# Optimization experiments

Measured on AMD Instinct MI355X. Metric: run time of the kernel, lower is better.

The kernel has to match this reference:

```python
import math
import numpy as np
import jax
import jax.numpy as jnp
from jax import lax

D_MODEL = 1024
BATCH = 4
SEQ = 4096
DEPTH = 2

HEAD_DIM = 64
ROT_DIM = HEAD_DIM // 4
ROPE_THETA = 500000.0
RMS_EPS = 1e-6
MASK_VALUE = -1e30

A_HEADS = 4
A_VDIM = 2 * HEAD_DIM
A_QBLOCK = 128
A_WIDTH = A_HEADS * A_VDIM

B_PATTERNS = ((128, 1), (512, 4), (2048, 16))
B_GROUPS = 3
B_HEADS = 4
B_BAND = 64
B_WIDTH = B_HEADS * HEAD_DIM

GRID_W = 64
C_HEADS = 4
NA_KH = 8
NA_KW = 16
NA_QB = 16
NA_KSPAN = 2 * NA_KW
C_WIDTH = C_HEADS * HEAD_DIM

N_BRANCHES = 3
BR_WIDTH = A_WIDTH + B_WIDTH + C_WIDTH
A_QK_COLS = A_HEADS * 2 * HEAD_DIM
B_COLS = B_GROUPS * B_HEADS * HEAD_DIM
IN_SPLITS = (A_QK_COLS, A_QK_COLS, A_WIDTH, B_COLS, B_COLS, B_COLS, C_WIDTH, C_WIDTH, C_WIDTH, BR_WIDTH, N_BRANCHES * D_MODEL)
IN_COLS = 2 * A_QK_COLS + A_WIDTH + 3 * B_COLS + 3 * C_WIDTH + BR_WIDTH + N_BRANCHES * D_MODEL


def rms_norm(x, gain):
    xf = x.astype(jnp.float32)
    y = xf * lax.rsqrt(jnp.mean(xf * xf, axis=-1, keepdims=True) + RMS_EPS)
    return (y * gain.astype(jnp.float32)).astype(x.dtype)


def rope_tables(positions):
    inv = np.float32(ROPE_THETA) ** (-np.arange(0, ROT_DIM, 2, dtype=np.float32) / np.float32(ROT_DIM))
    ang = positions.astype(jnp.float32)[..., None] * jnp.asarray(inv, dtype=jnp.float32)
    return jnp.cos(ang), jnp.sin(ang)


def apply_partial_rope(t, cos, sin):
    shp = cos.shape[:2] + (1,) * (t.ndim - 3) + cos.shape[-1:]
    cos = cos.reshape(shp).astype(t.dtype)
    sin = sin.reshape(shp).astype(t.dtype)
    half = ROT_DIM // 2
    t1, t2, rest = t[..., :half], t[..., half:ROT_DIM], t[..., ROT_DIM:]
    return jnp.concatenate([t1 * cos - t2 * sin, t2 * cos + t1 * sin, rest], axis=-1)


def split_cols(t, sizes):
    idx, acc = [], 0
    for s in sizes[:-1]:
        acc += s
        idx.append(acc)
    return jnp.split(t, idx, axis=-1)


def diff_attention(q, k, v, lam, lambda_init, subln_gain):
    bn, s_len = q.shape[:2]
    nq = s_len // A_QBLOCK
    scale = HEAD_DIM ** -0.5
    qb = jnp.moveaxis(q.reshape(bn, nq, A_QBLOCK, A_HEADS, 2, HEAD_DIM), 1, 0)

    def one_block(qi):
        s = jnp.einsum('bqhcd,bkhcd->bhcqk', qi, k).astype(jnp.float32) * scale
        p = jax.nn.softmax(s, axis=-1)
        a = (p[:, :, 0] - lam * p[:, :, 1]).astype(v.dtype)
        return jnp.einsum('bhqk,bkhe->bqhe', a, v)

    o = lax.map(one_block, qb)
    o = jnp.moveaxis(o, 0, 1).reshape(bn, s_len, A_HEADS, A_VDIM)
    o = rms_norm(o, subln_gain) * (1.0 - lambda_init)
    return o.reshape(bn, s_len, A_WIDTH)


def dilated_group(q, k, v, dilation, radius):
    bn, s_len, h, dh = q.shape
    L = s_len // dilation

    def to_sub(t):
        return jnp.moveaxis(t.reshape(bn, L, dilation, h, dh), 2, 1)

    qs, ks, vs = to_sub(q), to_sub(k), to_sub(v)
    nb = -(-L // B_BAND)
    lp = nb * B_BAND
    qb = jnp.pad(qs, ((0, 0), (0, 0), (0, lp - L), (0, 0), (0, 0))).reshape(bn, dilation, nb, B_BAND, h, dh)
    pad_kv = ((0, 0), (0, 0), (B_BAND, lp - L + B_BAND), (0, 0), (0, 0))
    kp = jnp.pad(ks, pad_kv).reshape(bn, dilation, nb + 2, B_BAND, h, dh)
    vp = jnp.pad(vs, pad_kv).reshape(bn, dilation, nb + 2, B_BAND, h, dh)
    kw = jnp.concatenate([kp[:, :, :-2], kp[:, :, 1:-1], kp[:, :, 2:]], axis=3)
    vw = jnp.concatenate([vp[:, :, :-2], vp[:, :, 1:-1], vp[:, :, 2:]], axis=3)
    s = jnp.einsum('bmnqhd,bmnkhd->bmnhqk', qb, kw).astype(jnp.float32) * (HEAD_DIM ** -0.5)
    qi = np.arange(nb)[:, None, None] * B_BAND + np.arange(B_BAND)[None, :, None]
    kj = np.arange(nb)[:, None, None] * B_BAND + np.arange(3 * B_BAND)[None, None, :] - B_BAND
    valid = (np.abs(kj - qi) <= radius) & (kj >= 0) & (kj < L)
    s = jnp.where(valid[None, None, :, None], s, MASK_VALUE)
    m = jnp.max(s, axis=-1, keepdims=True)
    e = jnp.exp(s - m)
    den = jnp.sum(e, axis=-1, keepdims=True)
    o = jnp.einsum('bmnhqk,bmnkhd->bmnqhd', (e / den).astype(v.dtype), vw)
    lse = jnp.moveaxis((m + jnp.log(den))[..., 0], 3, 4)
    o = o.reshape(bn, dilation, lp, h, dh)[:, :, :L]
    o = jnp.moveaxis(o, 1, 2).reshape(bn, s_len, h, dh)
    lse = lse.reshape(bn, dilation, lp, h)[:, :, :L]
    lse = jnp.moveaxis(lse, 1, 2).reshape(bn, s_len, h)
    return o, lse


def dilated_mixture(q, k, v):
    outs, lses = [], []
    for g, (window, dilation) in enumerate(B_PATTERNS):
        o, lse = dilated_group(q[:, :, g], k[:, :, g], v[:, :, g], dilation, (window // 2) // dilation)
        outs.append(o)
        lses.append(lse)
    alpha = jax.nn.softmax(jnp.stack(lses, axis=0), axis=0)
    o = jnp.einsum('gbsh,gbshd->bshd', alpha.astype(outs[0].dtype), jnp.stack(outs, axis=0))
    bn, s_len = q.shape[:2]
    return o.reshape(bn, s_len, B_WIDTH)


def neighborhood_attention(q, k, v, rpb):
    bn, s_len, h, dh = q.shape
    rows = s_len // GRID_W
    kh = min(NA_KH, rows)
    ncb = GRID_W // NA_QB
    r_idx = np.arange(rows)
    row_start = np.clip(r_idx - kh // 2, 0, rows - kh)
    row_idx = row_start[:, None] + np.arange(kh)[None, :]
    blk_start = np.clip(np.arange(ncb) * NA_QB - NA_KW // 2, 0, GRID_W - NA_KSPAN)
    col_idx = blk_start[:, None] + np.arange(NA_KSPAN)[None, :]
    qcol = np.arange(ncb)[:, None] * NA_QB + np.arange(NA_QB)[None, :]
    col_start = np.clip(qcol - NA_KW // 2, 0, GRID_W - NA_KW)
    col_valid = (col_idx[:, None, :] >= col_start[..., None]) & (col_idx[:, None, :] < col_start[..., None] + NA_KW)
    mask = np.broadcast_to(col_valid[:, :, None, :], (ncb, NA_QB, kh, NA_KSPAN)).reshape(ncb, NA_QB, kh * NA_KSPAN)

    def gather_kv(t):
        g = t.reshape(bn, rows, GRID_W, h, dh)[:, row_idx]
        g = g[:, :, :, col_idx]
        g = jnp.moveaxis(g, 3, 2)
        return g.reshape(bn, rows, ncb, kh * NA_KSPAN, h, dh)

    kg, vg = gather_kv(k), gather_kv(v)
    qb = q.reshape(bn, rows, ncb, NA_QB, h, dh)
    s = jnp.einsum('brnqhd,brnkhd->brnhqk', qb, kg).astype(jnp.float32) * (HEAD_DIM ** -0.5)
    dr_i = row_idx - r_idx[:, None] + (NA_KH - 1)
    dc_i = np.clip(col_idx[:, None, :] - qcol[..., None] + (NA_KW - 1), 0, 2 * NA_KW - 2)
    bias = rpb[:, dr_i[:, None, None, :, None], dc_i[None, :, :, None, :]]
    bias = jnp.transpose(bias, (1, 2, 0, 3, 4, 5)).reshape(rows, ncb, h, NA_QB, kh * NA_KSPAN)
    s = jnp.where(mask[None, None, :, None], s + bias.astype(jnp.float32), MASK_VALUE)
    p = jax.nn.softmax(s, axis=-1).astype(v.dtype)
    o = jnp.einsum('brnhqk,brnkhd->brnqhd', p, vg)
    return o.reshape(bn, s_len, C_WIDTH)


def hybrid_layer(x, c_act, cos, sin, layer, norm_gain, w_ada, b_ada, w_in, diff_lambda, diff_subln_gain, na_rpb, w_branch, w_out):
    bn, s_len, _ = x.shape
    shift, scale, gate = jnp.split(c_act @ w_ada + b_ada, 3, axis=-1)
    h = rms_norm(x, norm_gain) * (1.0 + scale[:, None]) + shift[:, None]
    proj = h @ w_in
    a_q, a_k, a_v, b_q, b_k, b_v, c_q, c_k, c_v, z, g = split_cols(proj, IN_SPLITS)

    a_q = apply_partial_rope(a_q.reshape(bn, s_len, A_HEADS, 2, HEAD_DIM), cos, sin)
    a_k = apply_partial_rope(a_k.reshape(bn, s_len, A_HEADS, 2, HEAD_DIM), cos, sin)
    a_v = a_v.reshape(bn, s_len, A_HEADS, A_VDIM)
    lambda_init = 0.8 - 0.6 * math.exp(-0.3 * layer)
    lq1, lk1, lq2, lk2 = diff_lambda.astype(jnp.float32)
    lam = jnp.exp(jnp.sum(lq1 * lk1)) - jnp.exp(jnp.sum(lq2 * lk2)) + lambda_init
    y_a = diff_attention(a_q, a_k, a_v, lam, lambda_init, diff_subln_gain)

    b_q = apply_partial_rope(b_q.reshape(bn, s_len, B_GROUPS, B_HEADS, HEAD_DIM), cos, sin)
    b_k = apply_partial_rope(b_k.reshape(bn, s_len, B_GROUPS, B_HEADS, HEAD_DIM), cos, sin)
    b_v = b_v.reshape(bn, s_len, B_GROUPS, B_HEADS, HEAD_DIM)
    y_b = dilated_mixture(b_q, b_k, b_v)

    y_c = neighborhood_attention(c_q.reshape(bn, s_len, C_HEADS, HEAD_DIM), c_k.reshape(bn, s_len, C_HEADS, HEAD_DIM), c_v.reshape(bn, s_len, C_HEADS, HEAD_DIM), na_rpb)

    y = jnp.concatenate([y_a, y_b, y_c], axis=-1) * jax.nn.silu(z)
    gates = jax.nn.sigmoid(g.reshape(bn, s_len, N_BRANCHES, D_MODEL))
    bounds = ((0, A_WIDTH), (A_WIDTH, A_WIDTH + B_WIDTH), (A_WIDTH + B_WIDTH, BR_WIDTH))
    merged = gates[:, :, 0] * (y[..., bounds[0][0]:bounds[0][1]] @ w_branch[bounds[0][0]:bounds[0][1]])
    merged = merged + gates[:, :, 1] * (y[..., bounds[1][0]:bounds[1][1]] @ w_branch[bounds[1][0]:bounds[1][1]])
    merged = merged + gates[:, :, 2] * (y[..., bounds[2][0]:bounds[2][1]] @ w_branch[bounds[2][0]:bounds[2][1]])
    out = merged @ w_out
    return x + gate[:, None] * out


def setup_inputs(seed: int = 0) -> dict:
    key = jax.random.key(seed)
    ks = jax.random.split(key, 13)
    f32 = jnp.float32
    nrm = jax.random.normal
# ... rest of the reference not shown
```

## Files before the change

### kernel.hip

```cpp
#include <hip/hip_runtime.h>
#include <hip/hip_cooperative_groups.h>
#include <cstdio>
#include <cstdint>
namespace cg = cooperative_groups;

#ifndef MK_MULTI
#define MK_MULTI 0
#endif

typedef unsigned short bf16_t;
typedef short bf16x8 __attribute__((ext_vector_type(8)));
typedef short s16x4 __attribute__((ext_vector_type(4)));
typedef float f32x4 __attribute__((ext_vector_type(4)));
typedef float f32x2 __attribute__((ext_vector_type(2)));
typedef float f32x16 __attribute__((ext_vector_type(16)));
typedef unsigned u32x4 __attribute__((ext_vector_type(4)));
typedef unsigned u32x2 __attribute__((ext_vector_type(2)));
#define DEV __device__ __forceinline__

constexpr int T = 16384, SEQ = 4096, DM = 1024, NB = 4;
constexpr int IN_COLS = 8704;
constexpr float RMS_EPS = 1e-6f;
constexpr float SCALE = 0.125f;

// ... 485 lines not shown
            w[2] = cvtpk(bflo(old[2]) + bflo(g[2]) * v1[0], bfhi(old[2]) + bfhi(g[2]) * v1[1]);
            w[3] = cvtpk(bflo(old[3]) + bflo(g[3]) * v1[2], bfhi(old[3]) + bfhi(g[3]) * v1[3]);
            *(u32x4*)(M + (size_t)row * 1024 + col) = w;
          }
        }
    });
}

DEV void phase_out(const Params& p, int layer, const float* __restrict__ xin) {
  const char* M = p.ws + OFF_H;
  const char* W = p.ws + OFF_WOUT + (size_t)layer * 1024 * 2048;
  const float* mod = (const float*)(p.ws + OFF_MOD) + (size_t)layer * 4 * 3072 + 2048;
  float* out = p.out;
  __syncthreads();
  gemm_stream([&](int i, GUnit& u) -> bool {
      int pm, pn; if (!gemm_next(i, 64, 4, pm, pn)) return false;
      u.a = M + (size_t)pm * 256 * 2048; u.b = W + (size_t)pn * 256 * 2048; u.nt = 16; u.pm = pm; u.pn = pn; u.s = 0; return true; },
    [&](f32x4 (&acc)[2][2][4][2], const GUnit& u, int wr, int wc, int fr, int fq) {
      const int b = u.pm >> 4;
#pragma unroll
      for (int bj = 0; bj < 2; ++bj) {
        const int col = u.pn * 256 + bj * 128 + wc * 32 + fq * 8;
        const f32x4 g0 = *(const f32x4*)(mod + b * 3072 + col), g1 = *(const f32x4*)(mod + b * 3072 + col + 4);
#pragma unroll
        for (int ai = 0; ai < 2; ++ai)
#pragma unroll
          for (int m = 0; m < 4; ++m) {
            const int row = u.pm * 256 + ai * 128 + wr * 64 + m * 16 + fr;
            const f32x4 x0 = *(const f32x4*)(xin + (size_t)row * 1024 + col), x1 = *(const f32x4*)(xin + (size_t)row * 1024 + col + 4);
            *(f32x4*)(out + (size_t)row * 1024 + col) = x0 + g0 * acc[ai][bj][m][0];
            *(f32x4*)(out + (size_t)row * 1024 + col + 4) = x1 + g1 * acc[ai][bj][m][1];
          }
      }
    });
  __syncthreads();
  if (layer == 0) cvt_win_layer(p, 1);
}

#define KSWZ_A(row, colB) ((row) * 256 + ((colB) ^ (((row) & 7) << 4)))
#define KSWZ_S(row, colB) ((row) * 128 + ((colB) ^ ((((row) >> 1) & 7) << 4)))
template <int DV> DEV int v_st(int k, int c) { const int kk = (k & ~0xC) | ((k & 4) << 1) | ((k & 8) >> 1); return ((kk >> 3) * (DV / 32) + (c >> 5)) * 512 + ((kk & 7) * 32 + (c & 31)) * 2; }
DEV int v_rd_base(int lane) { return ((lane & 3) << 3) | (((lane >> 2) & 3) << 6) | (((lane >> 4) & 1) << 5) | (((lane >> 5) & 1) << 8); }
template <int OFF> DEV s16x4 tr_read(int vb) { s16x4 r; asm volatile("ds_read_b64_tr_b16 %0, %1 offset:%2" : "=&v"(r) : "v"(vb), "i"(OFF) : "memory"); return r; }
template <int DV, int D0> DEV void pv_one(f32x16& od, int vb, bf16x8 pa0, bf16x8 pa1, bf16x8 pa2, bf16x8 pa3) {
  constexpr int KS = (DV / 32) * 1024, HF = (DV / 32) * 512;
  const s16x4 l0 = tr_read<D0 * 512 + 0 * KS>(vb), h0 = tr_read<D0 * 512 + 0 * KS + HF>(vb), l1 = tr_read<D0 * 512 + 1 * KS>(vb), h1 = tr_read<D0 * 512 + 1 * KS + HF>(vb);
  const s16x4 l2 = tr_read<D0 * 512 + 2 * KS>(vb), h2 = tr_read<D0 * 512 + 2 * KS + HF>(vb), l3 = tr_read<D0 * 512 + 3 * KS>(vb), h3 = tr_read<D0 * 512 + 3 * KS + HF>(vb);
  asm volatile("s_waitcnt lgkmcnt(0)" ::: "memory"); __builtin_amdgcn_sched_barrier(0);
#define PK(L, H) (bf16x8){L[0], L[1], L[2], L[3], H[0], H[1], H[2], H[3]}
  od = __builtin_amdgcn_mfma_f32_32x32x16_bf16(pa0, PK(l0, h0), od, 0, 0, 0);
  od = __builtin_amdgcn_mfma_f32_32x32x16_bf16(pa1, PK(l1, h1), od, 0, 0, 0);
  od = __builtin_amdgcn_mfma_f32_32x32x16_bf16(pa2, PK(l2, h2), od, 0, 0, 0);
  od = __builtin_amdgcn_mfma_f32_32x32x16_bf16(pa3, PK(l3, h3), od, 0, 0, 0);
#undef PK
}

template <int MODE>
DEV void attn_unit(const Params& p, int layer, int u) {
  constexpr int DV = (MODE == 0) ? 128 : 64, ND = DV / 32;
  constexpr int TB = (MODE == 0) ? 16384 : 8192;
  constexpr float C = SCALE * 1.4426950408889634f;
  constexpr float THRRAW = 8.0f / SCALE;
  const int tid = ltid(), wid = tid >> 6, lane = tid & 63, r32 = lane & 31, hi = lane >> 5;
  char* V_lds = smem; char* K_lds = smem + 2 * TB;
  float* wsc = (float*)(smem + 131072) + wid * 64; float* li_l = wsc; float* al_l = wsc + 32;
  float* rpb_l = (float*)(smem + 131072 + 2048);

  int b = 0, h = 0, NT = 0, tfirst = 0;
  int g = 0, rr = 1, mres = 0, blk = 0, Lsub = 0;
  int r0 = 0, row_lo = 0, qrow = 0, qcol = 0, rs = 0, cs = 0;
  const bf16_t *Qp, *Kb, *Vb; int ldkv;
  int qtok;
  int coff = 0;
  if (MODE == 0) {
    const int pair = ((u & 7) << 1) | (u >> 8), qb = (u >> 3) & 31; b = pair >> 2; h = pair & 3;
    const int g4 = wid >> 1, cm = wid & 1; coff = cm * 64;
    qtok = b * SEQ + qb * 128 + g4 * 32 + r32;
    Qp = (const bf16_t*)(p.ws + OFF_AQK) + (size_t)qtok * 1024 + h * 128 + cm * 64;
    Kb = (const bf16_t*)(p.ws + OFF_AQK) + 512 + h * 128; Vb = (const bf16_t*)(p.ws + OFF_AV) + h * 128; ldkv = 0;
    NT = 64; tfirst = 0;
  } else if (MODE == 1) {
    b = u / 192; int rem = u % 192; h = rem / 48; rem %= 48; g = rem / 16; const int uu = rem % 16;
    rr = (g == 0) ? 1 : (g == 1 ? 4 : 16); Lsub = SEQ / rr; mres = uu % rr; blk = uu / rr;
    const int qn = blk * 256 + wid * 32 + r32;
    qtok = b * SEQ + qn * rr + mres;
    Qp = (const bf16_t*)(p.ws + OFF_BQ) + (size_t)qtok * 768 + g * 256 + h * 64;
    Kb = (const bf16_t*)(p.ws + OFF_BK) + g * 256 + h * 64; Vb = (const bf16_t*)(p.ws + OFF_BV) + g * 256 + h * 64; ldkv = 768;
    tfirst = (blk == 0) ? 1 : 0; int tl = (Lsub - (blk * 256 - 64)) / 64 - 1; if (tl > 5) tl = 5; NT = tl + 1;
  } else {
    b = u >> 6; h = (u >> 4) & 3; r0 = (u & 15) * 4;
    qrow = r0 + (wid >> 1); qcol = (wid & 1) * 32 + r32;
    qtok = b * SEQ + qrow * 64 + qcol;
    Qp = (const bf16_t*)(p.ws + OFF_C) + (size_t)qtok * 768 + h * 64;
    Kb = (const bf16_t*)(p.ws + OFF_C) + 256 + h * 64; Vb = (const bf16_t*)(p.ws + OFF_C) + 512 + h * 64; ldkv = 768;
    row_lo = r0 - 4; if (row_lo < 0) row_lo = 0; if (row_lo > 56) row_lo = 56;
    int rl3 = r0 + 3 - 4; if (rl3 < 0) rl3 = 0; if (rl3 > 56) rl3 = 56;
    NT = rl3 + 8 - row_lo; tfirst = 0;
    rs = qrow - 4; if (rs < 0) rs = 0; if (rs > 56) rs = 56;
    cs = qcol - 8; if (cs < 0) cs = 0; if (cs > 48) cs = 48;
    const float* rp = p.rpb + ((size_t)layer * 4 + h) * 465;
    if (tid < 465) rpb_l[tid] = rp[tid] * (1.0f / SCALE);
  }
  (void)ldkv;

  bf16x8 qr[4];
#pragma unroll
  for (int d0 = 0; d0 < 4; ++d0) qr[d0] = *(const bf16x8*)(Qp + d0 * 16 + hi * 8);

  bf16x8 st0, st1, st2, st3;
  auto key_tok = [&](int t, int i) -> int {
    if (MODE == 0) return b * SEQ + t * 64 + i;
    if (MODE == 1) return b * SEQ + (blk * 256 - 64 + 64 * t + i) * rr + mres;
    return b * SEQ + (row_lo + t) * 64 + i;
  };
  auto sload = [&](int t) {
    if (MODE == 0) {
      const int sr = tid >> 4, sc = (tid & 15) * 8;
      const size_t k0 = (size_t)key_tok(t, sr), k1 = (size_t)key_tok(t, 32 + sr);
      st0 = *(const bf16x8*)(Vb + k0 * 512 + sc); st1 = *(const bf16x8*)(Vb + k1 * 512 + sc);
      st2 = *(const bf16x8*)(Kb + k0 * 1024 + sc); st3 = *(const bf16x8*)(Kb + k1 * 1024 + sc);
    } else {
      const int sr = tid >> 3, sc = (tid & 7) * 8;
      const size_t k0 = (size_t)key_tok(t, sr);
      st0 = *(const bf16x8*)(Vb + k0 * 768 + sc); st2 = *(const bf16x8*)(Kb + k0 * 768 + sc);
    }
  };
  auto swrite = [&](int buf) {
    if (MODE == 0) {
      const int sr = tid >> 4, sc = (tid & 15) * 8;
      *(bf16x8*)(V_lds + buf * TB + v_st<128>(sr, sc)) = st0; *(bf16x8*)(V_lds + buf * TB + v_st<128>(32 + sr, sc)) = st1;
      *(bf16x8*)(K_lds + buf * TB + KSWZ_A(sr, sc * 2)) = st2; *(bf16x8*)(K_lds + buf * TB + KSWZ_A(32 + sr, sc * 2)) = st3;
    } else {
      const int sr = tid >> 3, sc = (tid & 7) * 8;
      *(bf16x8*)(V_lds + buf * TB + v_st<64>(sr, sc)) = st0;
      *(bf16x8*)(K_lds + buf * TB + KSWZ_S(sr, sc * 2)) = st2;
    }
  };

  float m_reg = -1e30f, l_reg = 0.f;
  f32x16 o[ND];
#pragma unroll
  for (int d = 0; d < ND; ++d) o[d] = f32x16{};
  const int vb0 = (int)(uintptr_t)V_lds + v_rd_base(lane);

  sload(tfirst); swrite(0);
  __syncthreads();
  for (int t = tfirst, it = 0; t < NT; ++t, ++it) {
    const int buf = it & 1;
    const bool more = (t + 1 < NT);
    if (more) sload(t + 1);
    bool active = true;
    if (MODE == 1) { const int tn0 = blk * 256 - 64 + 64 * t, qa = blk * 256 + wid * 32; active = (tn0 + 63 >= qa - 64) && (tn0 <= qa + 31 + 64); }
    if (MODE == 2) { const int kr = row_lo + t; active = (kr >= rs) && (kr < rs + 8); }
    if (active) {
      f32x16 p0 = f32x16{}, p1 = f32x16{};
      const char* Kt = K_lds + buf * TB;
#pragma unroll
      for (int d0 = 0; d0 < 4; ++d0) {
        const int cb = (coff + d0 * 16 + hi * 8) * 2;
        bf16x8 b0, b1;
        if (MODE == 0) { b0 = *(const bf16x8*)(Kt + KSWZ_A(r32, cb)); b1 = *(const bf16x8*)(Kt + KSWZ_A(32 + r32, cb)); }
        else { b0 = *(const bf16x8*)(Kt + KSWZ_S(r32, cb)); b1 = *(const bf16x8*)(Kt + KSWZ_S(32 + r32, cb)); }
        p0 = __builtin_amdgcn_mfma_f32_32x32x16_bf16(b0, qr[d0], p0, 0, 0, 0);
        p1 = __builtin_amdgcn_mfma_f32_32x32x16_bf16(b1, qr[d0], p1, 0, 0, 0);
      }
      if (MODE == 1) {
        const int tn0 = blk * 256 - 64 + 64 * t, qn = blk * 256 + wid * 32 + r32;
#pragma unroll
        for (int r = 0; r < 16; ++r) {
          const int d0k = tn0 + crow(r, hi) - qn, d1k = d0k + 32;
          if (d0k > 64 || d0k < -64) p0[r] = -INFINITY;
          if (d1k > 64 || d1k < -64) p1[r] = -INFINITY;
        }
      }
      if (MODE == 2) {
        const int kr = row_lo + t; const int rb = (kr - qrow + 7) * 31;
#pragma unroll
        for (int r = 0; r < 16; ++r) {
          const int kc0 = crow(r, hi), kc1 = kc0 + 32;
          int dc0 = kc0 - qcol + 15, dc1 = kc1 - qcol + 15;
          dc0 = dc0 < 0 ? 0 : (dc0 > 30 ? 30 : dc0); dc1 = dc1 < 0 ? 0 : (dc1 > 30 ? 30 : dc1);
          const float b0 = rpb_l[rb + dc0], b1 = rpb_l[rb + dc1];
          p0[r] = (kc0 >= cs && kc0 < cs + 16) ? p0[r] + b0 : -INFINITY;
          p1[r] = (kc1 >= cs && kc1 < cs + 16) ? p1[r] + b1 : -INFINITY;
        }
      }
      float pmax = p0[0];
#pragma unroll
      for (int r = 1; r < 16; ++r) pmax = fmaxf(pmax, p0[r]);
#pragma unroll
      for (int r = 0; r < 16; ++r) pmax = fmaxf(pmax, p1[r]);
      { auto sw = __builtin_amdgcn_permlane32_swap(__float_as_uint(pmax), __float_as_uint(pmax), false, false);
        pmax = fmaxf(__uint_as_float(sw[0]), __uint_as_float(sw[1])); }
      float mn, alpha;
      if (__all(pmax - m_reg <= THRRAW)) { mn = m_reg; alpha = 1.f; }
      else { mn = fmaxf(m_reg, pmax); alpha = __builtin_amdgcn_exp2f((m_reg - mn) * C); m_reg = mn; }
      const float mnC = -mn * C;
      float ps = 0.f;
#pragma unroll
      for (int r = 0; r < 16; ++r) { p0[r] = __builtin_amdgcn_exp2f(fmaf(p0[r], C, mnC)); ps += p0[r]; }
#pragma unroll
      for (int r = 0; r < 16; ++r) { p1[r] = __builtin_amdgcn_exp2f(fmaf(p1[r], C, mnC)); ps += p1[r]; }
      { auto sw = __builtin_amdgcn_permlane32_swap(__float_as_uint(ps), __float_as_uint(ps), false, false);
        ps = __uint_as_float(sw[0]) + __uint_as_float(sw[1]); }
      l_reg = l_reg * alpha + ps;
      bf16x8 pa0, pa1, pa2, pa3;
#define PK4(P, BASE, OUT) do { unsigned a0 = cvtpk(P[BASE + 0], P[BASE + 1]), a1 = cvtpk(P[BASE + 2], P[BASE + 3]); \
    unsigned b0_ = cvtpk(P[BASE + 4], P[BASE + 5]), b1_ = cvtpk(P[BASE + 6], P[BASE + 7]); \
    auto r0_ = __builtin_amdgcn_permlane32_swap(a0, b0_, false, false); auto r1_ = __builtin_amdgcn_permlane32_swap(a1, b1_, false, false); \
    u32x4 w_ = {r0_[0], r1_[0], r0_[1], r1_[1]}; OUT = *reinterpret_cast<bf16x8*>(&w_); } while (0)
      PK4(p0, 0, pa0); PK4(p0, 8, pa1); PK4(p1, 0, pa2); PK4(p1, 8, pa3);
#undef PK4
      if (__any(alpha < 1.f)) {
        if (hi == 0) al_l[r32] = alpha;
        asm volatile("s_waitcnt lgkmcnt(0)" ::: "memory");
        float af[16];
#pragma unroll
        for (int r = 0; r < 16; ++r) af[r] = al_l[crow(r, hi)];
#pragma unroll
        for (int d = 0; d < ND; ++d)
#pragma unroll
          for (int r = 0; r < 16; ++r) o[d][r] *= af[r];
      }
      const int vb = vb0 + buf * TB;
      pv_one<DV, 0>(o[0], vb, pa0, pa1, pa2, pa3);
      pv_one<DV, 1>(o[1], vb, pa0, pa1, pa2, pa3);
      if (DV == 128) { pv_one<DV, 2>(o[ND - 2], vb, pa0, pa1, pa2, pa3); pv_one<DV, 3>(o[ND - 1], vb, pa0, pa1, pa2, pa3); }
    }
    if (more) swrite(buf ^ 1);
    __syncthreads();
  }

  if (hi == 0) li_l[r32] = l_reg;
  asm volatile("s_waitcnt lgkmcnt(0)" ::: "memory");
  float rli[16];
#pragma unroll
  for (int r = 0; r < 16; ++r) rli[r] = 1.0f / li_l[crow(r, hi)];
  const int qtok0 = __shfl(qtok, 0);
  if (MODE == 0) {
    const int g4 = wid >> 1, cm = wid & 1;
    float* X = (float*)smem + g4 * 4096;
    const float lam = ((const float*)(p.ws + OFF_LAM))[layer];
    if (cm == 1) {
#pragma unroll
      for (int d = 0; d < ND; ++d)
#pragma unroll
        for (int r = 0; r < 16; ++r) X[crow(r, hi) * 128 + d * 32 + r32] = -lam * o[d][r] * rli[r];
    }
    __syncthreads();
    if (cm == 0) {
      float ss[16];
#pragma unroll
      for (int r = 0; r < 16; ++r) ss[r] = 0.f;
#pragma unroll
      for (int d = 0; d < ND; ++d)
#pragma unroll
        for (int r = 0; r < 16; ++r) { const float dv = o[d][r] * rli[r] + X[crow(r, hi) * 128 + d * 32 + r32]; o[d][r] = dv; ss[r] += dv * dv; }
#pragma unroll
      for (int r = 0; r < 16; ++r) {
        float s = ss[r];
        s += __shfl_xor(s, 1); s += __shfl_xor(s, 2); s += __shfl_xor(s, 4); s += __shfl_xor(s, 8); s += __shfl_xor(s, 16);
        const float li = 0.8f - 0.6f * __expf(-0.3f * (float)layer);
        ss[r] = rsqrtf(s * (1.0f / 128.0f) + RMS_EPS) * (1.0f - li);
      }
      const bf16_t* Z = (const bf16_t*)(p.ws + OFF_Z); bf16_t* Y = (bf16_t*)(p.ws + OFF_Y);
#pragma unroll
      for (int d = 0; d < ND; ++d) {
        const float gn = p.subln[layer * 128 + d * 32 + r32];
#pragma unroll
        for (int r = 0; r < 16; ++r) {
          const size_t idx = (size_t)(qtok0 + crow(r, hi)) * 1024 + h * 128 + d * 32 + r32;
          const float y = o[d][r] * ss[r] * gn * siluf(bf2f(Z[idx]));
          Y[idx] = (bf16_t)(cvtpk(y, y) & 0xffffu);
        }
      }
    }
  } else if (MODE == 1) {
    bf16_t* OB = (bf16_t*)(p.ws + OFF_BQ);
    float* LSE = (float*)(p.ws + OFF_LSE);
    const int tokw = b * SEQ + (blk * 256 + wid * 32) * rr + mres;
#pragma unroll
    for (int d = 0; d < ND; ++d)
#pragma unroll
      for (int r = 0; r < 16; ++r) {
        const size_t idx = (size_t)(tokw + crow(r, hi) * rr) * 768 + g * 256 + h * 64 + d * 32 + r32;
        const float y = o[d][r] * rli[r];
        OB[idx] = (bf16_t)(cvtpk(y, y) & 0xffffu);
      }
    if (hi == 0) LSE[((size_t)g * T + qtok) * 4 + h] = m_reg * SCALE + __logf(l_reg);
  } else {
    const bf16_t* Z = (const bf16_t*)(p.ws + OFF_Z); bf16_t* Y = (bf16_t*)(p.ws + OFF_Y);
#pragma unroll
    for (int d = 0; d < ND; ++d)
#pragma unroll
      for (int r = 0; r < 16; ++r) {
        const size_t idx = (size_t)(qtok0 + crow(r, hi)) * 1024 + 768 + h * 64 + d * 32 + r32;
        const float y = o[d][r] * rli[r] * siluf(bf2f(Z[idx]));
        Y[idx] = (bf16_t)(cvtpk(y, y) & 0xffffu);
      }
  }
  __syncthreads();
}

DEV void phase_attn(const Params& p, int layer) {
  for (int u = blockIdx.x; u < 512; u += gridDim.x) attn_unit<0>(p, layer, u);
  for (int u = blockIdx.x; u < 768; u += gridDim.x) attn_unit<1>(p, layer, u);
  for (int u = blockIdx.x; u < 256; u += gridDim.x) attn_unit<2>(p, layer, u);
}

__global__ void __launch_bounds__(512, 1) mk_forward(Params p) {
  cg::grid_group grid = cg::this_grid();
  unsigned* bar = (unsigned*)(p.ws + OFF_BAR);
  volatile LAS unsigned* st = (volatile LAS unsigned*)(LAS unsigned*)(smem + 131072 + 3968);
  if (threadIdx.x == 0) { st[0] = 0u; st[1] = 0u; }
  if (blockIdx.x == 0) for (int i = threadIdx.x; i < XCD_BAR_WORDS; i += 512) __hip_atomic_store(bar + i, 0u, __ATOMIC_RELAXED, __HIP_MEMORY_SCOPE_AGENT);
  phase0(p);
  grid.sync();
  XcdBarrier xb = xcd_barrier_post(bar, st);
#pragma unroll 1
  for (int layer = 0; layer < 2; ++layer) {
    const float* xin = layer == 0 ? p.x : p.out;
    phase_norm(p, layer, xin);
    xcd_barrier(xb);
    phase_inproj(p);
    xcd_barrier(xb);
    phase_attn(p, layer);
    xcd_barrier(xb);
    phase_gates(p);
    xcd_barrier(xb);
    phase_merge(p, layer);
    xcd_barrier(xb);
    phase_out(p, layer, xin);
    xcd_barrier(xb);
  }
  phase_final(p);
}

extern "C" void kernel_launch(void* const* d_in, const int* in_sizes, int n_in, void* d_out, int out_size, void* d_ws, size_t ws_size, hipStream_t stream) {
  static int grid_blocks = 0;
  if (ws_size < WS_NEED) { fprintf(stderr, "kernel_launch: workspace too small: %zu < %zu\n", ws_size, WS_NEED); return; }
  if (!grid_blocks) {
    int dev = 0, cus = 0, per_cu = 0;
    hipGetDevice(&dev);
    hipDeviceGetAttribute(&cus, hipDeviceAttributeMultiprocessorCount, dev);
    if (hipFuncSetAttribute((const void*)mk_forward, hipFuncAttributeMaxDynamicSharedMemorySize, LDS_BYTES) != hipSuccess) { fprintf(stderr, "kernel_launch: LDS attribute failed\n"); return; }
    hipOccupancyMaxActiveBlocksPerMultiprocessor(&per_cu, mk_forward, 512, LDS_BYTES);
    if (per_cu < 1) { fprintf(stderr, "kernel_launch: occupancy 0\n"); return; }
    grid_blocks = cus;
  }
  Params p{};
  p.x = (const float*)d_in[0]; p.c = (const float*)d_in[1]; p.pos = (const int*)d_in[2]; p.norm_gain = (const float*)d_in[3];
  p.w_ada = (const float*)d_in[4]; p.b_ada = (const float*)d_in[5]; p.w_in = (const float*)d_in[6]; p.diff_lambda = (const float*)d_in[7];
  p.subln = (const float*)d_in[8]; p.rpb = (const float*)d_in[9]; p.w_branch = (const float*)d_in[10]; p.w_out = (const float*)d_in[11];
  p.final_gain = (const float*)d_in[12]; p.out = (float*)d_out; p.ws = (char*)d_ws;
  void* args[] = {&p};
  hipError_t e = hipLaunchCooperativeKernel((void*)mk_forward, dim3(grid_blocks), dim3(512), args, LDS_BYTES, stream);
  if (e != hipSuccess) fprintf(stderr, "cooperative launch failed: %s (grid %d)\n", hipGetErrorString(e), grid_blocks);
}
```

Before: 1.763 ms.

## Add software-pipelined differential-attention unit overlapping QK^T, softmax and PV

Replaces the generic branch-A attention unit with a dedicated routine. It double-buffers K/V tiles in LDS and splits the online softmax into partial and finish halves, so the QK^T MFMAs for one tile interleave with the exp and PV work of the previous tile. It also skips the rescale when the running max grows by less than a threshold. This aims to hide MFMA and exp latency and cut rescale work, at the cost of more registers and more complex scheduling barriers.

```diff
diff --git a/kernel.hip b/kernel.hip
--- a/kernel.hip
+++ b/kernel.hip
@@ -811,8 +811,155 @@
   __syncthreads();
 }
 
+DEV void smA_partial(f32x16& p0, f32x16& p1, float& m_reg, float& alpha) {
+  constexpr float C = SCALE * 1.4426950408889634f; constexpr float THRRAW = 8.0f / SCALE;
+  float pmax = p0[0];
+#pragma unroll
+  for (int r = 1; r < 16; ++r) pmax = fmaxf(pmax, p0[r]);
+#pragma unroll
+  for (int r = 0; r < 16; ++r) pmax = fmaxf(pmax, p1[r]);
+  { auto sw = __builtin_amdgcn_permlane32_swap(__float_as_uint(pmax), __float_as_uint(pmax), false, false);
+    pmax = fmaxf(__uint_as_float(sw[0]), __uint_as_float(sw[1])); }
+  float mn;
+  if (__builtin_expect(__all(pmax - m_reg <= THRRAW), 1)) { mn = m_reg; alpha = 1.f; }
+  else { mn = fmaxf(m_reg, pmax); alpha = __builtin_amdgcn_exp2f((m_reg - mn) * C); m_reg = mn; }
+  const float mnC = -mn * C;
+#pragma unroll
+  for (int r = 0; r < 16; ++r) p0[r] = fmaf(p0[r], C, mnC);
+#pragma unroll
+  for (int r = 0; r < 16; ++r) p1[r] = fmaf(p1[r], C, mnC);
+#pragma unroll
+  for (int r = 0; r < 16; ++r) p0[r] = __builtin_amdgcn_exp2f(p0[r]);
+}
+DEV void smA_finish(f32x16& p0, f32x16& p1, float alpha, float& l_reg, bf16x8& pa0, bf16x8& pa1, bf16x8& pa2, bf16x8& pa3) {
+#pragma unroll
+  for (int r = 0; r < 16; ++r) p1[r] = __builtin_amdgcn_exp2f(p1[r]);
+  float ps = 0.f;
+#pragma unroll
+  for (int r = 0; r < 16; ++r) ps += p0[r];
+#pragma unroll
+  for (int r = 0; r < 16; ++r) ps += p1[r];
+  { auto sw = __builtin_amdgcn_permlane32_swap(__float_as_uint(ps), __float_as_uint(ps), false, false);
+    ps = __uint_as_float(sw[0]) + __uint_as_float(sw[1]); }
+  l_reg = l_reg * alpha + ps;
+#define PK4(P, BASE, OUT) do { unsigned a0 = cvtpk(P[BASE + 0], P[BASE + 1]), a1 = cvtpk(P[BASE + 2], P[BASE + 3]); \
+    unsigned b0_ = cvtpk(P[BASE + 4], P[BASE + 5]), b1_ = cvtpk(P[BASE + 6], P[BASE + 7]); \
+    auto r0_ = __builtin_amdgcn_permlane32_swap(a0, b0_, false, false); auto r1_ = __builtin_amdgcn_permlane32_swap(a1, b1_, false, false); \
+    u32x4 w_ = {r0_[0], r1_[0], r0_[1], r1_[1]}; OUT = *reinterpret_cast<bf16x8*>(&w_); } while (0)
+  PK4(p0, 0, pa0); PK4(p0, 8, pa1); PK4(p1, 0, pa2); PK4(p1, 8, pa3);
+#undef PK4
+}
+
+DEV void attn_unit_A(const Params& p, int layer, int u) {
+  constexpr int TB = 16384;
+  const int tid = ltid(), wid = tid >> 6, lane = tid & 63, r32 = lane & 31, hi = lane >> 5;
+  char* V_lds = smem; char* K_lds = smem + 2 * TB;
+  float* wsc = (float*)(smem + 131072) + wid * 64; float* li_l = wsc; float* al_l = wsc + 32;
+  const int pair = ((u & 7) << 1) | (u >> 8), qb = (u >> 3) & 31, b = pair >> 2, h = pair & 3;
+  const int g4 = wid >> 1, cm = wid & 1, coff = cm * 64;
+  const int qtok = b * SEQ + qb * 128 + g4 * 32 + r32;
+  const bf16_t* Qp = (const bf16_t*)(p.ws + OFF_AQK) + (size_t)qtok * 1024 + h * 128 + cm * 64;
+  const int sr = tid >> 4, sc = (tid & 15) * 8;
+  const bf16_t* Kt0 = (const bf16_t*)(p.ws + OFF_AQK) + (size_t)(b * SEQ + sr) * 1024 + 512 + h * 128 + sc;
+  const bf16_t* Vt0 = (const bf16_t*)(p.ws + OFF_AV) + (size_t)(b * SEQ + sr) * 512 + h * 128 + sc;
+  constexpr int NT = 64;
+  bf16x8 qr[4];
+#pragma unroll
+  for (int d0 = 0; d0 < 4; ++d0) qr[d0] = *(const bf16x8*)(Qp + d0 * 16 + hi * 8);
+  const int vst0 = v_st<128>(sr, sc), vst1 = v_st<128>(32 + sr, sc), kst0 = KSWZ_A(sr, sc * 2), kst1 = KSWZ_A(32 + sr, sc * 2);
+  const int vb0 = (int)(uintptr_t)V_lds + v_rd_base(lane);
+  bf16x8 sv0, sv1, sk0, sk1;
+#define SLOAD(t) do { sv0 = *(const bf16x8*)(Vt0 + (size_t)(t) * 64 * 512); sv1 = *(const bf16x8*)(Vt0 + (size_t)((t) * 64 + 32) * 512); \
+    sk0 = *(const bf16x8*)(Kt0 + (size_t)(t) * 64 * 1024); sk1 = *(const bf16x8*)(Kt0 + (size_t)((t) * 64 + 32) * 1024); } while (0)
+#define SWRITE(bf) do { *(bf16x8*)(V_lds + (bf) * TB + vst0) = sv0; *(bf16x8*)(V_lds + (bf) * TB + vst1) = sv1; \
+    *(bf16x8*)(K_lds + (bf) * TB + kst0) = sk0; *(bf16x8*)(K_lds + (bf) * TB + kst1) = sk1; } while (0)
+#define SBAR() __builtin_amdgcn_sched_barrier(0)
+#define QKT(P0, P1, bf) do { P0 = f32x16{}; P1 = f32x16{}; const char* Kt_ = K_lds + (bf) * TB; _Pragma("unroll") for (int d0 = 0; d0 < 4; ++d0) { const int cb = (coff + d0 * 16 + hi * 8) * 2; \
+    const bf16x8 b0 = *(const bf16x8*)(Kt_ + KSWZ_A(r32, cb)); const bf16x8 b1 = *(const bf16x8*)(Kt_ + KSWZ_A(32 + r32, cb)); \
+    P0 = __builtin_amdgcn_mfma_f32_32x32x16_bf16(b0, qr[d0], P0, 0, 0, 0); P1 = __builtin_amdgcn_mfma_f32_32x32x16_bf16(b1, qr[d0], P1, 0, 0, 0); } } while (0)
+#define PVD(bf) do { const int vb_ = vb0 + (bf) * TB; pv_one<128, 0>(o[0], vb_, pa0, pa1, pa2, pa3); pv_one<128, 1>(o[1], vb_, pa0, pa1, pa2, pa3); \
+    pv_one<128, 2>(o[2], vb_, pa0, pa1, pa2, pa3); pv_one<128, 3>(o[3], vb_, pa0, pa1, pa2, pa3); } while (0)
+#define RESC(a) do { if (__any((a) < 1.f)) { if (hi == 0) al_l[r32] = (a); asm volatile("s_waitcnt lgkmcnt(0)" ::: "memory"); \
+    _Pragma("unroll") for (int r = 0; r < 16; ++r) { const float af_ = al_l[crow(r, hi)]; o[0][r] *= af_; o[1][r] *= af_; o[2][r] *= af_; o[3][r] *= af_; } } } while (0)
+  float m_reg = -1e30f, l_reg = 0.f;
+  f32x16 o[4] = {f32x16{}, f32x16{}, f32x16{}, f32x16{}};
+  f32x16 pA0, pA1, pB0, pB1; float alA, alB; bf16x8 pa0, pa1, pa2, pa3;
+  SLOAD(0); SWRITE(0); __syncthreads();
+  QKT(pA0, pA1, 0); smA_partial(pA0, pA1, m_reg, alA);
+  SLOAD(1); SWRITE(1); __syncthreads();
+  for (int j = 1; j + 1 < NT; j += 2) {
+    SBAR(); QKT(pB0, pB1, 1);
+    smA_finish(pA0, pA1, alA, l_reg, pa0, pa1, pa2, pa3); SBAR();
+    SLOAD(j + 1); SBAR();
+    PVD(0); smA_partial(pB0, pB1, m_reg, alB);
+    __syncthreads(); SWRITE(0);
+    RESC(alB); __syncthreads();
+    SBAR(); QKT(pA0, pA1, 0);
+    smA_finish(pB0, pB1, alB, l_reg, pa0, pa1, pa2, pa3); SBAR();
+    SLOAD(j + 2); SBAR();
+    PVD(1); smA_partial(pA0, pA1, m_reg, alA);
+    __syncthreads(); SWRITE(1);
+    RESC(alA); __syncthreads();
+  }
+  SBAR(); QKT(pB0, pB1, 1);
+  smA_finish(pA0, pA1, alA, l_reg, pa0, pa1, pa2, pa3); SBAR();
+  PVD(0); smA_partial(pB0, pB1, m_reg, alB);
+  __syncthreads(); RESC(alB);
+  smA_finish(pB0, pB1, alB, l_reg, pa0, pa1, pa2, pa3); SBAR();
+  PVD(1);
+#undef SLOAD
+#undef SWRITE
+#undef QKT
+#undef PVD
+#undef RESC
+  __syncthreads();
+  if (hi == 0) li_l[r32] = l_reg;
+  asm volatile("s_waitcnt lgkmcnt(0)" ::: "memory");
+  float rli[16];
+#pragma unroll
+  for (int r = 0; r < 16; ++r) rli[r] = 1.0f / li_l[crow(r, hi)];
+  const int qtok0 = b * SEQ + qb * 128 + g4 * 32;
+  float* X = (float*)smem + g4 * 4096;
+  const float lam = ((const float*)(p.ws + OFF_LAM))[layer];
+  if (cm == 1) {
+#pragma unroll
+    for (int d = 0; d < 4; ++d)
+#pragma unroll
+      for (int r = 0; r < 16; ++r) X[crow(r, hi) * 128 + d * 32 + r32] = -lam * o[d][r] * rli[r];
+  }
+  __syncthreads();
+  if (cm == 0) {
+    float ss[16];
+#pragma unroll
+    for (int r = 0; r < 16; ++r) ss[r] = 0.f;
+#pragma unroll
+    for (int d = 0; d < 4; ++d)
+#pragma unroll
+      for (int r = 0; r < 16; ++r) { const float dv = o[d][r] * rli[r] + X[crow(r, hi) * 128 + d * 32 + r32]; o[d][r] = dv; ss[r] += dv * dv; }
+    const float li = 0.8f - 0.6f * __expf(-0.3f * (float)layer);
+#pragma unroll
+    for (int r = 0; r < 16; ++r) {
+      float s = ss[r];
+      s += __shfl_xor(s, 1); s += __shfl_xor(s, 2); s += __shfl_xor(s, 4); s += __shfl_xor(s, 8); s += __shfl_xor(s, 16);
+      ss[r] = rsqrtf(s * (1.0f / 128.0f) + RMS_EPS) * (1.0f - li);
+    }
+    const bf16_t* Z = (const bf16_t*)(p.ws + OFF_Z); bf16_t* Y = (bf16_t*)(p.ws + OFF_Y);
+#pragma unroll
+    for (int d = 0; d < 4; ++d) {
+      const float gn = p.subln[layer * 128 + d * 32 + r32];
+#pragma unroll
+      for (int r = 0; r < 16; ++r) {
+        const size_t idx = (size_t)(qtok0 + crow(r, hi)) * 1024 + h * 128 + d * 32 + r32;
+        const float y = o[d][r] * ss[r] * gn * siluf(bf2f(Z[idx]));
+        Y[idx] = (bf16_t)(cvtpk(y, y) & 0xffffu);
+      }
+    }
+  }
+  __syncthreads();
+}
+
 DEV void phase_attn(const Params& p, int layer) {
-  for (int u = blockIdx.x; u < 512; u += gridDim.x) attn_unit<0>(p, layer, u);
+  for (int u = blockIdx.x; u < 512; u += gridDim.x) attn_unit_A(p, layer, u);
   for (int u = blockIdx.x; u < 768; u += gridDim.x) attn_unit<1>(p, layer, u);
   for (int u = blockIdx.x; u < 256; u += gridDim.x) attn_unit<2>(p, layer, u);
 }
```

Result: faster. 1.714 ms (-2.8%).
